# Performance work log

Hardware: AMD Instinct MI355X
Metric: run time of the kernel (lower is better)

## Reference

```python
"""Hybrid parallel-branch decoder trunk (Griffin-style gated merge of four causal token mixers).

Inputs:
  x          (BATCH, SEQ, D_MODEL) float32 residual stream
  norm_g     (DEPTH, D_MODEL)               pre-mixer RMSNorm gains
  w_in       (DEPTH, D_MODEL, IN_COLS)      single combined input projection (all branches + merge gates)
  pool_w     (DEPTH, N_GROUPS, GROUP_W, GROUP_W)  per-group linear map of the pooling mixer
  pool_scale (DEPTH, BRANCH_W)              per-channel scale of the pooling mixer
  conv_w     (DEPTH, CONV_K, BRANCH_W)      depthwise conv (width 31) of the Conformer module
  conv_b     (DEPTH, BRANCH_W)
  conv_ln_g, conv_ln_b (DEPTH, BRANCH_W)    channel LayerNorm after the depthwise conv
  sgu_ln_g, sgu_ln_b   (DEPTH, BRANCH_W)    LayerNorm on the gMLP v half
  sgu_w      (DEPTH, N_GROUPS, CHUNK, CHUNK) per-group causal position-mixing matrices
  sgu_b      (DEPTH, N_GROUPS, CHUNK)       per-position bias of the spatial gating unit
  sc_w       (DEPTH, SHORT_K, BRANCH_W)     depthwise width-3 short conv
  w_branch   (DEPTH, N_BRANCH, BRANCH_W, D_MODEL) per-branch projection to D_MODEL
  w_o        (DEPTH, D_MODEL, D_MODEL)      single output projection after the gated merge
  final_g    (D_MODEL,)                     final RMSNorm gain
Output: (BATCH, SEQ, D_MODEL)
"""
import jax, jax.numpy as jnp
from jax import lax

D_MODEL = 1024
BATCH = 32
SEQ = 2048
DEPTH = 2

N_BRANCH = 4
BRANCH_W = D_MODEL // 2
N_GROUPS = 4
GROUP_W = BRANCH_W // N_GROUPS
POOL_WINDOWS = (2, 4, 8, 16)
CONV_K = 31
SHORT_K = 3
CHUNK = 128
N_PIECES = 12
N_BRANCH_COLS = N_PIECES * BRANCH_W
IN_COLS = N_BRANCH_COLS + N_BRANCH * D_MODEL
RMS_EPS = 1e-6
LN_EPS = 1e-5


def rms_norm(x, g):
    xf = x.astype(jnp.float32)
    y = xf * lax.rsqrt(jnp.mean(xf * xf, axis=-1, keepdims=True) + RMS_EPS)
    return (y * g.astype(jnp.float32)).astype(x.dtype)


def layer_norm(x, g, b):
    xf = x.astype(jnp.float32)
    mu = jnp.mean(xf, axis=-1, keepdims=True)
    var = jnp.mean(jnp.square(xf - mu), axis=-1, keepdims=True)
    y = (xf - mu) * lax.rsqrt(var + LN_EPS)
    return (y * g.astype(jnp.float32) + b.astype(jnp.float32)).astype(x.dtype)


def causal_dwconv(x, w):
    k, c = w.shape
    return lax.conv_general_dilated(
        x, w[:, None, :].astype(x.dtype), window_strides=(1,), padding=[(k - 1, 0)],
        dimension_numbers=("NWC", "WIO", "NWC"), feature_group_count=c)


def pool_mixer(xa, pool_w, pool_scale):
    b, s, _ = xa.shape
    xf = xa.astype(jnp.float32)
    csum = jnp.cumsum(xf, axis=1)
    t = jnp.arange(1, s + 1, dtype=jnp.float32)
    groups = []
    for j, win in enumerate(POOL_WINDOWS):
        cj = csum[..., j * GROUP_W:(j + 1) * GROUP_W]
        prev = jnp.pad(cj, ((0, 0), (win, 0), (0, 0)))[:, :s]
        mean = (cj - prev) / jnp.minimum(t, float(win))[None, :, None]
        groups.append(mean - xf[..., j * GROUP_W:(j + 1) * GROUP_W])
    pooled = jnp.stack(groups, axis=2)
    mixed = jnp.einsum("bsgc,gcd->bsgd", pooled, pool_w.astype(jnp.float32))
    return (mixed.reshape(b, s, BRANCH_W) * pool_scale.astype(jnp.float32)).astype(xa.dtype)


def conformer_conv(a, gb, conv_w, conv_b, ln_g, ln_b):
    y = a * jax.nn.sigmoid(gb)
    y = causal_dwconv(y, conv_w) + conv_b.astype(y.dtype)
    return jax.nn.silu(layer_norm(y, ln_g, ln_b))


def spatial_gating(u, v, ln_g, ln_b, sgu_w, sgu_b):
    b, s, _ = u.shape
    v = layer_norm(v, ln_g, ln_b).reshape(b, s // CHUNK, CHUNK, N_GROUPS, GROUP_W)
    mask = jnp.tril(jnp.ones((CHUNK, CHUNK), dtype=v.dtype))
    ws = sgu_w.astype(v.dtype) * mask[None]
    sp = jnp.einsum("gts,bnsgc->bntgc", ws, v) + sgu_b.T.astype(v.dtype)[None, None, :, :, None]
    return u * sp.reshape(b, s, BRANCH_W)


def short_gated_conv(bg, cg, xs, sc_w):
    return bg * causal_dwconv(cg * xs, sc_w)


def setup_inputs(seed: int = 0) -> dict:
    key = jax.random.key(seed)
    ks = jax.random.split(key, 20)
    f32 = jnp.float32
    nrm = lambda k, shape, scale: jax.random.normal(k, shape, f32) * scale
    return {
        "x": jax.random.normal(ks[0], (BATCH, SEQ, D_MODEL), f32),
        "norm_g": 1.0 + nrm(ks[1], (DEPTH, D_MODEL), 0.02),
        "w_in": nrm(ks[2], (DEPTH, D_MODEL, IN_COLS), D_MODEL ** -0.5),
        "pool_w": nrm(ks[3], (DEPTH, N_GROUPS, GROUP_W, GROUP_W), GROUP_W ** -0.5),
        "pool_scale": 1.0 + nrm(ks[4], (DEPTH, BRANCH_W), 0.02),
        "conv_w": nrm(ks[5], (DEPTH, CONV_K, BRANCH_W), CONV_K ** -0.5),
        "conv_b": nrm(ks[6], (DEPTH, BRANCH_W), 0.01),
        "conv_ln_g": 1.0 + nrm(ks[7], (DEPTH, BRANCH_W), 0.02),
        "conv_ln_b": nrm(ks[8], (DEPTH, BRANCH_W), 0.01),
        "sgu_ln_g": 1.0 + nrm(ks[9], (DEPTH, BRANCH_W), 0.02),
        "sgu_ln_b": nrm(ks[10], (DEPTH, BRANCH_W), 0.01),
        "sgu_w": nrm(ks[11], (DEPTH, N_GROUPS, CHUNK, CHUNK), CHUNK ** -0.5),
        "sgu_b": 1.0 + nrm(ks[12], (DEPTH, N_GROUPS, CHUNK), 0.01),
        "sc_w": nrm(ks[13], (DEPTH, SHORT_K, BRANCH_W), SHORT_K ** -0.5),
        "w_branch": nrm(ks[14], (DEPTH, N_BRANCH, BRANCH_W, D_MODEL), BRANCH_W ** -0.5),
        "w_o": nrm(ks[15], (DEPTH, D_MODEL, D_MODEL), D_MODEL ** -0.5),
        "final_g": 1.0 + nrm(ks[16], (D_MODEL,), 0.02),
    }


def reference(x, norm_g, w_in, pool_w, pool_scale, conv_w, conv_b, conv_ln_g, conv_ln_b,
              sgu_ln_g, sgu_ln_b, sgu_w, sgu_b, sc_w, w_branch, w_o, final_g):
    b, s, d = x.shape
    for l in range(DEPTH):
        h = rms_norm(x, norm_g[l])
        proj = jnp.einsum("bsd,dk->bsk", h, w_in[l].astype(h.dtype))
        (p_x, p_gate, c_a, c_b, c_gate, g_u, g_v, g_gate,
         s_b, s_c, s_x, s_gate) = jnp.split(proj[..., :N_BRANCH_COLS], N_PIECES, axis=-1)
        merge_gates = jax.nn.sigmoid(proj[..., N_BRANCH_COLS:].reshape(b, s, N_BRANCH, d))

        z_pool = pool_mixer(p_x, pool_w[l], pool_scale[l]) * jax.nn.silu(p_gate)
        z_conv = conformer_conv(c_a, c_b, conv_w[l], conv_b[l], conv_ln_g[l], conv_ln_b[l]) * jax.nn.silu(c_gate)
        z_sgu = spatial_gating(g_u, g_v, sgu_ln_g[l], sgu_ln_b[l], sgu_w[l], sgu_b[l]) * jax.nn.silu(g_gate)
        z_sc = short_gated_conv(s_b, s_c, s_x, sc_w[l]) * jax.nn.silu(s_gate)

        z = jnp.stack([z_pool, z_conv, z_sgu, z_sc], axis=2)
        branch_out = jnp.einsum("bsnc,ncd->bsnd", z, w_branch[l].astype(z.dtype))
        merged = jnp.sum(merge_gates * branch_out, axis=2)
        x = x + jnp.einsum("bsd,de->bse", merged, w_o[l].astype(merged.dtype))
    return rms_norm(x, final_g)
```

## Files before the change

### kernel.hip

```cpp
#include <hip/hip_runtime.h>
#include <hip/hip_cooperative_groups.h>
#include <cstdio>
namespace cg = cooperative_groups;

#ifndef MULTI_LAUNCH
#define MULTI_LAUNCH 0
#endif

#ifndef REP_N
#define REP_N 1
#endif
#ifndef REP_A
#define REP_A 1
#endif
#ifndef REP_B
#define REP_B 1
#endif
#ifndef REP_C
#define REP_C 1
#endif
#define REP_M0 1
#define REP_M1 1
#define REP_M2 1
#define REP_M3 1
// ... 19 lines not shown
    unsigned long long o_win, o_wb, o_wo, o_pw, o_sw, o_h, o_z, o_bar, o_proj;
};

__device__ __forceinline__ int otid() { int t = threadIdx.x; asm volatile("" : "+v"(t)); return t; }
__device__ __forceinline__ unsigned cvt_pk_bf16(float lo, float hi) { unsigned r; asm volatile("v_cvt_pk_bf16_f32 %0, %1, %2" : "=v"(r) : "v"(lo), "v"(hi)); return r; }
__device__ __forceinline__ bf16_t f2bf(float f) { unsigned u = __float_as_uint(f); u += 0x7FFFu + ((u >> 16) & 1u); return (bf16_t)(u >> 16); }
__device__ __forceinline__ void unpack8(const u32x4 v, float (&f)[8]) {
    f[0] = __uint_as_float(v.x << 16); f[1] = __uint_as_float(v.x & 0xffff0000u); f[2] = __uint_as_float(v.y << 16); f[3] = __uint_as_float(v.y & 0xffff0000u);
    f[4] = __uint_as_float(v.z << 16); f[5] = __uint_as_float(v.z & 0xffff0000u); f[6] = __uint_as_float(v.w << 16); f[7] = __uint_as_float(v.w & 0xffff0000u);
}
__device__ __forceinline__ u32x4 pack8(const float (&f)[8]) { u32x4 r; r.x = cvt_pk_bf16(f[0], f[1]); r.y = cvt_pk_bf16(f[2], f[3]); r.z = cvt_pk_bf16(f[4], f[5]); r.w = cvt_pk_bf16(f[6], f[7]); return r; }
__device__ __forceinline__ void unpack4(const u32x2 v, float (&f)[4]) { f[0] = __uint_as_float(v.x << 16); f[1] = __uint_as_float(v.x & 0xffff0000u); f[2] = __uint_as_float(v.y << 16); f[3] = __uint_as_float(v.y & 0xffff0000u); }
__device__ __forceinline__ float sigm(float x) { return __builtin_amdgcn_rcpf(1.0f + __expf(-x)); }
__device__ __forceinline__ float silu(float x) { return x * sigm(x); }
__device__ __forceinline__ void load8f(const float* p, float (&f)[8]) { const f32x4 a = *(const f32x4*)p, b = *(const f32x4*)(p + 4); f[0] = a[0]; f[1] = a[1]; f[2] = a[2]; f[3] = a[3]; f[4] = b[0]; f[5] = b[1]; f[6] = b[2]; f[7] = b[3]; }
__device__ __forceinline__ float wave_sum(float v) {
#pragma unroll
    for (int o = 32; o >= 1; o >>= 1) v += __shfl_xor(v, o);
    return v;
}
__device__ __forceinline__ u32x2 tr_read(unsigned lds_addr) { u32x2 r; asm volatile("ds_read_b64_tr_b16 %0, %1\n\ts_waitcnt lgkmcnt(0)" : "=&v"(r) : "v"(lds_addr) : "memory"); return r; }

namespace pg8 {
constexpr int BM = 256, BK = 64, HALF = 128, HTB = HALF * BK * 2, STAGE_BYTES = 8 * HTB, NXCD = 8, WGM = 8;
__device__ __forceinline__ int lds_byte(int r, int c) { const int st = (r >> 4) * 2 + (c >> 5), rr = r & 15, cc = c & 31, ob = rr * 64 + cc * 2; return st * 1024 + (ob ^ (((ob >> 9) & 1) << 5)); }
__device__ __forceinline__ void stage_rc(int b, int& R, int& C) { const int st = b / 1024, sb = b % 1024, swz = sb ^ (((sb >> 9) & 1) << 5); R = (st >> 1) * 16 + swz / 64; C = (st & 1) * 32 + (swz % 64) / 2; }
__device__ __forceinline__ int perm32(int rho) { const int n = rho >> 4, i = rho & 15; return 8 * (i >> 2) + 4 * n + (i & 3); }

struct Unit { int pm, pn, br; };
struct Gemm { const bf16_t* A; const bf16_t* Bt; };

template <int NM, int NN, int NBR>
struct Order {
    int G, c;
    __device__ __forceinline__ bool next(int i, Unit& u) const {
        constexpr int nwg = NM * NN;
        const int ti = i / NBR;
        const long L = (long)ti * G + c; if (L >= nwg) return false;
        int wgid = (int)L; { constexpr int q = nwg / NXCD, r = nwg % NXCD; const int xcd = wgid % NXCD, off = wgid / NXCD; wgid = (xcd < r ? xcd * (q + 1) : r * (q + 1) + (xcd - r) * q) + off; }
        constexpr int nig = WGM * NN; const int gid = wgid / nig, fm = gid * WGM, gsz = (NM - fm) < WGM ? (NM - fm) : WGM;
        u.pm = fm + ((wgid % nig) % gsz); u.pn = (wgid % nig) / gsz; u.br = i % NBR; return true;
    }
};

struct EpiProj {
    static constexpr bool PERM = true;
    static __device__ __forceinline__ bool zero_after(const Unit&) { return true; }
    bf16_t* O; bf16_t* G;
    __device__ __forceinline__ void operator()(f32x4 (&acc)[2][2][4][2], const Unit& u, int wr, int wc, int fr_, int fq) const {
        int fr = fr_; asm volatile("" : "+v"(fr));
        if (u.pn < GATE0 / BM) {
            const int row0 = u.pm * BM + wr * 64 + fr, col0 = (u.pn & 1) * BM + wc * 32 + 8 * fq;
            bf16_t* Op = O + (size_t)(u.pn >> 1) * TS * BWID;
#pragma unroll
            for (int ai = 0; ai < 2; ++ai)
#pragma unroll
                for (int m = 0; m < 4; ++m) { bf16_t* rowp = Op + (size_t)(row0 + ai * HALF + m * 16) * BWID + col0;
#pragma unroll
                    for (int bj = 0; bj < 2; ++bj) { const f32x4 v0 = acc[ai][bj][m][0], v1 = acc[ai][bj][m][1];
                        u32x4 w; w.x = cvt_pk_bf16(v0[0], v0[1]); w.y = cvt_pk_bf16(v0[2], v0[3]); w.z = cvt_pk_bf16(v1[0], v1[1]); w.w = cvt_pk_bf16(v1[2], v1[3]);
                        __builtin_nontemporal_store(w, (u32x4*)(rowp + bj * HALF)); } }
        } else {
            bf16_t* gb = G + ((size_t)u.pm * 16 + (u.pn - GATE0 / BM)) * 65536 + (((wr * 4 + wc) * 4 + fq) * 16 + fr) * 8;
#pragma unroll
            for (int ai = 0; ai < 2; ++ai)
#pragma unroll
                for (int m = 0; m < 4; ++m)
#pragma unroll
                    for (int bj = 0; bj < 2; ++bj) { const f32x4 v0 = acc[ai][bj][m][0], v1 = acc[ai][bj][m][1];
                        u32x4 w; w.x = cvt_pk_bf16(v0[0], v0[1]); w.y = cvt_pk_bf16(v0[2], v0[3]); w.z = cvt_pk_bf16(v1[0], v1[1]); w.w = cvt_pk_bf16(v1[2], v1[3]);
                        __builtin_nontemporal_store(w, (u32x4*)(gb + ((ai * 4 + m) * 2 + bj) * 4096)); }
        }
    }
};
struct EpiGate {
    static constexpr bool PERM = true;
    static __device__ __forceinline__ bool zero_after(const Unit& u) { return u.br == 3; }
    const bf16_t* G; bf16_t* merged;
    __device__ __forceinline__ void operator()(f32x4 (&acc)[2][2][4][2], const Unit& u, int wr, int wc, int fr_, int fq) const {
        int fr = fr_; asm volatile("" : "+v"(fr));
        const int lrow0 = wr * 64 + fr, lcol0 = wc * 32 + 8 * fq;
        const int br = u.br;
        const bf16_t* gp0 = G + ((size_t)u.pm * 16 + br * 4 + u.pn) * 65536 + (((wr * 4 + wc) * 4 + fq) * 16 + fr) * 8;
        bf16_t* mp0 = merged + ((size_t)u.pm * BM + lrow0) * DM + u.pn * BM + lcol0;
        const bool lastb = (br == 3);
        {
            u32x4 gc[2][4][2];
#pragma unroll
            for (int ai = 0; ai < 2; ++ai)
#pragma unroll
                for (int m = 0; m < 4; ++m)
#pragma unroll
                    for (int bj = 0; bj < 2; ++bj) gc[ai][m][bj] = *(const u32x4*)(gp0 + ((ai * 4 + m) * 2 + bj) * 4096);
#pragma unroll
            for (int ai = 0; ai < 2; ++ai)
#pragma unroll
                for (int m = 0; m < 4; ++m)
#pragma unroll
                    for (int bj = 0; bj < 2; ++bj) {
                        float a[8]; unpack8(gc[ai][m][bj], a);
#pragma unroll
                        for (int j = 0; j < 4; ++j) { acc[ai][bj][m][0][j] *= sigm(a[j]); acc[ai][bj][m][1][j] *= sigm(a[4 + j]); }
                        if (lastb) { const f32x4 v0 = acc[ai][bj][m][0], v1 = acc[ai][bj][m][1];
                            u32x4 w; w.x = cvt_pk_bf16(v0[0], v0[1]); w.y = cvt_pk_bf16(v0[2], v0[3]); w.z = cvt_pk_bf16(v1[0], v1[1]); w.w = cvt_pk_bf16(v1[2], v1[3]);
                            *(u32x4*)(mp0 + (size_t)(ai * HALF + m * 16) * DM + bj * HALF) = w; }
                    }
        }
        asm volatile("" ::: "memory");
        if (!lastb) {
            u32x4 gn[2][4][2];
#pragma unroll
            for (int ai = 0; ai < 2; ++ai)
#pragma unroll
                for (int m = 0; m < 4; ++m)
#pragma unroll
                    for (int bj = 0; bj < 2; ++bj) gn[ai][m][bj] = *(const u32x4*)(gp0 + 4 * 65536 + ((ai * 4 + m) * 2 + bj) * 4096);
#pragma unroll
            for (int ai = 0; ai < 2; ++ai)
#pragma unroll
                for (int m = 0; m < 4; ++m)
#pragma unroll
                    for (int bj = 0; bj < 2; ++bj) {
                        float b[8]; unpack8(gn[ai][m][bj], b);
#pragma unroll
                        for (int j = 0; j < 4; ++j) { acc[ai][bj][m][0][j] *= (1.0f + __expf(-b[j])); acc[ai][bj][m][1][j] *= (1.0f + __expf(-b[4 + j])); }
                    }
        }
    }
};
struct EpiRes {
    static constexpr bool PERM = false;
    static __device__ __forceinline__ bool zero_after(const Unit&) { return true; }
    const float* res; float* C; int ldc;
    __device__ __forceinline__ void operator()(const f32x4 (&acc)[2][2][4][2], const Unit& u, int wr, int wc, int fr_, int fq) const {
        int fr = fr_; asm volatile("" : "+v"(fr));
        const int row0 = u.pm * BM + wr * 64 + fr, col0 = u.pn * BM + wc * 32 + 4 * fq;
#pragma unroll
        for (int ai = 0; ai < 2; ++ai)
#pragma unroll
            for (int m = 0; m < 4; ++m) { const size_t off = (size_t)(row0 + ai * HALF + m * 16) * ldc + col0;
                f32x4 rv[2][2];
#pragma unroll
                for (int bj = 0; bj < 2; ++bj)
#pragma unroll
                    for (int n = 0; n < 2; ++n) rv[bj][n] = *(const f32x4*)(res + off + bj * HALF + n * 16);
#pragma unroll
                for (int bj = 0; bj < 2; ++bj)
#pragma unroll
                    for (int n = 0; n < 2; ++n) *(f32x4*)(C + off + bj * HALF + n * 16) = acc[ai][bj][m][n] + rv[bj][n]; }
    }
};

template <int K, size_t A_BR, size_t B_BR, class Epi, class Sched>
__device__ __forceinline__ void gemm_phase(LAS unsigned char* lds, const Gemm g, const Sched& S, const Epi& E) {
    const int tid = otid(), wid = __builtin_amdgcn_readfirstlane(tid >> 6), lane = tid & 63, wr = wid >> 2, wc = wid & 3, fr = lane & 15, fq = lane >> 4;
    constexpr int nt = K / BK;
    unsigned voffA[2], voffB[2];
#pragma unroll
    for (int i = 0; i < 2; ++i) { int R, C; stage_rc(tid * 16 + i * 8192, R, C); const int Rb = Epi::PERM ? ((R & ~31) + perm32(R & 31)) : R;
        voffA[i] = (unsigned)(R * K + C) * 2u; voffB[i] = (unsigned)(Rb * K + C) * 2u; }
    constexpr size_t kstep = (size_t)(BK * 2);
    constexpr size_t hstep = (size_t)HALF * K * 2;
    constexpr size_t tstep = 2 * hstep;
    const unsigned ldsw = (unsigned)wid * 1024u;
    const int aoff = lds_byte(wr * 64 + fr, fq * 8), boff = lds_byte(wc * 32 + fr, fq * 8);
#define PG8_SA(b, h) (((b) * 2 + (h)) * HTB)
#define PG8_SB(b, h) ((4 + (b) * 2 + (h)) * HTB)
#define PG8_STAGE(bufoff, gbase, voff) do { _Pragma("unroll") for (int _i = 0; _i < 2; ++_i) \
        __builtin_amdgcn_global_load_lds((const unsigned*)((const char*)(gbase) + (voff)[_i]), (LAS unsigned*)(lds + (bufoff) + ldsw + _i * 8192), 16, 0, 0); } while (0)
#define PG8_LDA(dst, b, h) do { _Pragma("unroll") for (int m = 0; m < 4; ++m) _Pragma("unroll") for (int k = 0; k < 2; ++k) dst[m][k] = *(const LAS bf16x8*)(lds + PG8_SA(b, h) + aoff + m * 2048 + k * 1024); } while (0)
#define PG8_LDB(dst, b, h) do { _Pragma("unroll") for (int n = 0; n < 2; ++n) _Pragma("unroll") for (int k = 0; k < 2; ++k) dst[n][k] = *(const LAS bf16x8*)(lds + PG8_SB(b, h) + boff + n * 2048 + k * 1024); } while (0)
#define PG8_MMA(ai, bj, At, Bt) do { __builtin_amdgcn_s_setprio(1); _Pragma("unroll") for (int m = 0; m < 4; ++m) _Pragma("unroll") for (int n = 0; n < 2; ++n) _Pragma("unroll") for (int k = 0; k < 2; ++k) \
        acc[ai][bj][m][n] = __builtin_amdgcn_mfma_f32_16x16x32_bf16(Bt[n][k], At[m][k], acc[ai][bj][m][n], 0, 0, 0); __builtin_amdgcn_s_setprio(0); } while (0)
#define PG8_WAIT_V(n) asm volatile("s_waitcnt vmcnt(" #n ")" ::: "memory")
#define PG8_WAIT_L(n) asm volatile("s_waitcnt lgkmcnt(" #n ")" ::: "memory")
#define PG8_BAR __builtin_amdgcn_s_barrier()
#define PG8_SCHED __builtin_amdgcn_sched_barrier(0)
    Unit cur, nxt; int ui = 0;
    if (!S.next(0, cur)) return;
    f32x4 acc[2][2][4][2];
#pragma unroll
    for (int a = 0; a < 2; ++a)
#pragma unroll
        for (int b = 0; b < 2; ++b)
#pragma unroll
            for (int m = 0; m < 4; ++m)
#pragma unroll
                for (int n = 0; n < 2; ++n) acc[a][b][m][n] = (f32x4){0.f, 0.f, 0.f, 0.f};
    bf16x8 At[4][2], B0[2][2], B1[2][2];
    const char* cA = (const char*)g.A + (size_t)cur.pm * tstep + (size_t)cur.br * A_BR; const char* cB = (const char*)g.Bt + (size_t)cur.pn * tstep + (size_t)cur.br * B_BR;
    PG8_STAGE(PG8_SB(0, 0), cB, voffB); PG8_STAGE(PG8_SA(0, 0), cA, voffA); PG8_STAGE(PG8_SB(0, 1), cB + hstep, voffB); PG8_STAGE(PG8_SA(0, 1), cA + hstep, voffA);
    if (wr == 1) PG8_BAR;
    PG8_WAIT_V(4); PG8_BAR;
    PG8_STAGE(PG8_SB(1, 0), cB + kstep, voffB); PG8_STAGE(PG8_SA(1, 0), cA + kstep, voffA); PG8_STAGE(PG8_SB(1, 1), cB + hstep + kstep, voffB);
    PG8_WAIT_V(6); PG8_BAR;
    for (;;) {
        const bool has_next = S.next(ui + 1, nxt);
        const char* nA = has_next ? (const char*)g.A + (size_t)nxt.pm * tstep + (size_t)nxt.br * A_BR : cA; const char* nB = has_next ? (const char*)g.Bt + (size_t)nxt.pn * tstep + (size_t)nxt.br * B_BR : cB;
        for (int t = 0; t < nt; t += 2) {
            const bool last = (t == nt - 2);
            const char* a1 = cA + (size_t)(t + 1) * kstep;
            const char* a2 = last ? nA : cA + (size_t)(t + 2) * kstep; const char* b2 = last ? nB : cB + (size_t)(t + 2) * kstep;
            const char* a3 = a2 + kstep; const char* b3 = b2 + kstep;
            PG8_LDB(B0, 0, 0); PG8_SCHED; PG8_LDA(At, 0, 0); PG8_STAGE(PG8_SA(1, 1), a1 + hstep, voffA);
            PG8_WAIT_L(8); PG8_BAR; PG8_WAIT_L(0); PG8_MMA(0, 0, At, B0); PG8_BAR; PG8_SCHED;
            PG8_LDB(B1, 0, 1); PG8_STAGE(PG8_SB(0, 0), b2, voffB);
            PG8_BAR; PG8_WAIT_L(0); PG8_MMA(0, 1, At, B1); PG8_BAR;
            PG8_LDA(At, 0, 1); PG8_STAGE(PG8_SA(0, 0), a2, voffA);
            PG8_BAR; PG8_WAIT_L(0); PG8_MMA(1, 0, At, B0); PG8_BAR; PG8_SCHED;
            PG8_STAGE(PG8_SB(0, 1), b2 + hstep, voffB);
            PG8_WAIT_V(6); PG8_BAR; PG8_MMA(1, 1, At, B1); PG8_BAR;
            PG8_LDB(B0, 1, 0); PG8_SCHED; PG8_LDA(At, 1, 0); PG8_STAGE(PG8_SA(0, 1), a2 + hstep, voffA);
            PG8_WAIT_L(8); PG8_BAR; PG8_WAIT_L(0); PG8_MMA(0, 0, At, B0); PG8_BAR; PG8_SCHED;
            PG8_LDB(B1, 1, 1); PG8_STAGE(PG8_SB(1, 0), b3, voffB);
            PG8_BAR; PG8_WAIT_L(0); PG8_MMA(0, 1, At, B1); PG8_BAR;
            PG8_LDA(At, 1, 1); PG8_STAGE(PG8_SA(1, 0), a3, voffA);
            PG8_BAR; PG8_WAIT_L(0); PG8_MMA(1, 0, At, B0); PG8_BAR; PG8_SCHED;
            PG8_STAGE(PG8_SB(1, 1), b3 + hstep, voffB);
            PG8_WAIT_V(6); PG8_BAR; PG8_MMA(1, 1, At, B1); PG8_BAR;
        }
        E(acc, cur, wr, wc, fr, fq);
        if (!has_next) break;
        if (Epi::zero_after(cur))
#pragma unroll
        for (int a = 0; a < 2; ++a)
#pragma unroll
            for (int b = 0; b < 2; ++b)
#pragma unroll
                for (int m = 0; m < 4; ++m)
#pragma unroll
                    for (int n = 0; n < 2; ++n) acc[a][b][m][n] = (f32x4){0.f, 0.f, 0.f, 0.f};
        cur = nxt; cA = nA; cB = nB; ++ui;
    }
    PG8_WAIT_V(0);
    if (wr == 0) PG8_BAR;
    PG8_BAR;
#undef PG8_SA
#undef PG8_SB
#undef PG8_STAGE
#undef PG8_LDA
#undef PG8_LDB
#undef PG8_MMA
#undef PG8_WAIT_V
#undef PG8_WAIT_L
#undef PG8_BAR
#undef PG8_SCHED
}
}

__device__ __forceinline__ void transpose_tile(const float* __restrict__ src, int R, int C, bf16_t* __restrict__ dst, int tr, int tc, LAS float* sm) {
    const int tid = otid();
#pragma unroll
    for (int i = 0; i < 8; ++i) { const int idx = tid + 512 * i, r = idx >> 6, c = idx & 63; sm[r * 65 + c] = src[(size_t)(tr * 64 + r) * C + tc * 64 + c]; }
    __syncthreads();
#pragma unroll
    for (int i = 0; i < 8; ++i) { const int idx = tid + 512 * i, c = idx >> 6, r = idx & 63; dst[(size_t)(tc * 64 + c) * R + tr * 64 + r] = f2bf(sm[r * 65 + c]); }
    __syncthreads();
}
__device__ void phase_prep(const Params& p, LAS unsigned char* lds) {
    LAS float* sm = (LAS float*)lds;
    bf16_t* win = (bf16_t*)(p.ws + p.o_win); bf16_t* wb = (bf16_t*)(p.ws + p.o_wb); bf16_t* wo = (bf16_t*)(p.ws + p.o_wo); bf16_t* pw = (bf16_t*)(p.ws + p.o_pw); bf16_t* sw = (bf16_t*)(p.ws + p.o_sw);
    constexpr int T_WIN = 16 * 160, T_WB = 8 * 16, T_WO = 16 * 16, T_PW = 4;
    constexpr int N0 = DEPTH * T_WIN, N1 = N0 + 8 * T_WB, N2 = N1 + DEPTH * T_WO, N3 = N2 + 8 * T_PW;
    for (int i = blockIdx.x; i < N3; i += gridDim.x) {
        if (i < N0) { const int l = i / T_WIN, t = i % T_WIN; transpose_tile(p.in[2] + (size_t)l * DM * INC, DM, INC, win + (size_t)l * DM * INC, t / 160, t % 160, sm); }
        else if (i < N1) { const int j = i - N0, m = j / T_WB, t = j % T_WB; transpose_tile(p.in[14] + (size_t)m * BWID * DM, BWID, DM, wb + (size_t)m * BWID * DM, t / 16, t % 16, sm); }
        else if (i < N2) { const int j = i - N1, l = j / T_WO, t = j % T_WO; transpose_tile(p.in[15] + (size_t)l * DM * DM, DM, DM, wo + (size_t)l * DM * DM, t / 16, t % 16, sm); }
        else { const int j = i - N2, m = j / T_PW, t = j % T_PW; transpose_tile(p.in[3] + (size_t)m * 128 * 128, 128, 128, pw + (size_t)m * 128 * 128, t / 2, t % 2, sm); }
    }
    const float* sgw = p.in[11];
    for (int i = blockIdx.x * 512 + otid(); i < DEPTH * 4 * 128 * 128; i += gridDim.x * 512) { const int s = i & 127, t = (i >> 7) & 127; sw[i] = (s <= t) ? f2bf(sgw[i]) : (bf16_t)0; }
}

__device__ void phase_norm_bf16(const float* __restrict__ xin, const float* __restrict__ g, bf16_t* __restrict__ h, int rows) {
    const int tid = otid(), lane = tid & 63, w = tid >> 6;
    float gv[2][8];
    load8f(g + 8 * lane, gv[0]); load8f(g + 512 + 8 * lane, gv[1]);
    for (int row = blockIdx.x * 8 + w; row < rows; row += gridDim.x * 8) {
        const float* xr = xin + (size_t)row * DM + 8 * lane;
        float v[2][8]; load8f(xr, v[0]); load8f(xr + 512, v[1]);
        float ss = 0.f;
#pragma unroll
        for (int i = 0; i < 2; ++i)
#pragma unroll
            for (int j = 0; j < 8; ++j) ss += v[i][j] * v[i][j];
        ss = wave_sum(ss);
        const float r = rsqrtf(ss * (1.0f / 1024.0f) + 1e-6f);
#pragma unroll
        for (int i = 0; i < 2; ++i) { float o[8];
#pragma unroll
            for (int j = 0; j < 8; ++j) o[j] = v[i][j] * r * gv[i][j];
            *(u32x4*)(h + (size_t)row * DM + 512 * i + 8 * lane) = pack8(o); }
    }
}
__device__ void phase_norm_final(float* __restrict__ x, const float* __restrict__ g, int rows) {
    const int tid = otid(), lane = tid & 63, w = tid >> 6;
    float gv[2][8];
    load8f(g + 8 * lane, gv[0]); load8f(g + 512 + 8 * lane, gv[1]);
    for (int row = blockIdx.x * 8 + w; row < rows; row += gridDim.x * 8) {
        float* xr = x + (size_t)row * DM + 8 * lane;
        float v[2][8]; load8f(xr, v[0]); load8f(xr + 512, v[1]);
        float ss = 0.f;
#pragma unroll
        for (int i = 0; i < 2; ++i)
#pragma unroll
            for (int j = 0; j < 8; ++j) ss += v[i][j] * v[i][j];
        ss = wave_sum(ss);
        const float r = rsqrtf(ss * (1.0f / 1024.0f) + 1e-6f);
#pragma unroll
        for (int i = 0; i < 2; ++i) {
            f32x4 a, b;
#pragma unroll
            for (int j = 0; j < 4; ++j) { a[j] = v[i][j] * r * gv[i][j]; b[j] = v[i][4 + j] * r * gv[i][4 + j]; }
            *(f32x4*)(xr + 512 * i) = a; *(f32x4*)(xr + 512 * i + 4) = b; }
    }
}

#define PO(k) ((size_t)(k) * TS * BWID)
__device__ void mix_sc(const Params& p, int l, const bf16_t* __restrict__ proj, bf16_t* __restrict__ z3, int r0, int pos0) {
    const int tid = otid(), lane = tid & 63, w = tid >> 6, c0 = lane * 8;
    const float* scw = p.in[13] + (size_t)l * 3 * BWID + c0;
    float w0[8], w1[8], w2[8]; load8f(scw, w0); load8f(scw + BWID, w1); load8f(scw + 2 * BWID, w2);
    const int r = r0 + 16 * w, pos = pos0 + 16 * w;
    float p2[8], p1[8];
    if (pos > 0) {
        float a[8], b[8];
        unpack8(*(const u32x4*)(proj + (size_t)(r - 2) * BWID + PO(9) + c0), a); unpack8(*(const u32x4*)(proj + (size_t)(r - 2) * BWID + PO(10) + c0), b);
#pragma unroll
        for (int j = 0; j < 8; ++j) p2[j] = a[j] * b[j];
        unpack8(*(const u32x4*)(proj + (size_t)(r - 1) * BWID + PO(9) + c0), a); unpack8(*(const u32x4*)(proj + (size_t)(r - 1) * BWID + PO(10) + c0), b);
#pragma unroll
        for (int j = 0; j < 8; ++j) p1[j] = a[j] * b[j];
    } else {
#pragma unroll
        for (int j = 0; j < 8; ++j) { p2[j] = 0.f; p1[j] = 0.f; }
    }
#pragma unroll 4
    for (int jj = 0; jj < 16; ++jj) {
        const bf16_t* pr = proj + (size_t)(r + jj) * BWID + c0;
        float vb[8], vc[8], vx[8], vg[8], o[8];
        unpack8(*(const u32x4*)(pr + PO(8)), vb); unpack8(*(const u32x4*)(pr + PO(9)), vc); unpack8(*(const u32x4*)(pr + PO(10)), vx); unpack8(*(const u32x4*)(pr + PO(11)), vg);
#pragma unroll
        for (int j = 0; j < 8; ++j) { const float cur = vc[j] * vx[j]; const float cv = w0[j] * p2[j] + w1[j] * p1[j] + w2[j] * cur; o[j] = vb[j] * cv * silu(vg[j]); p2[j] = p1[j]; p1[j] = cur; }
        *(u32x4*)(z3 + (size_t)(r + jj) * BWID + c0) = pack8(o);
    }
}

__device__ void mix_conv(const Params& p, int l, const bf16_t* __restrict__ proj, bf16_t* __restrict__ z1, int r0, int pos0, LAS unsigned char* lds) {
    const int tid = otid(), lane = tid & 63, w = tid >> 6, c0 = lane * 8;
    LAS unsigned char* Y = lds; LAS unsigned char* W = lds + 94 * VP;
    const float* cw = p.in[5] + (size_t)l * 31 * BWID;
    for (int i = tid; i < 31 * 64; i += 512) { const int k = i >> 6, cgp = i & 63; float f[8]; load8f(cw + k * BWID + cgp * 8, f); *(LAS u32x4*)(W + k * 1024 + cgp * 16) = pack8(f); }
    float bias[8], lng[8], lnb[8];
    load8f(p.in[6] + (size_t)l * BWID + c0, bias); load8f(p.in[7] + (size_t)l * BWID + c0, lng); load8f(p.in[8] + (size_t)l * BWID + c0, lnb);
// ... 192 lines not shown
        else if (br == 1) for (int rr = 0; rr < REP_M1; ++rr) { mix_conv(p, l, proj, z + zs, r0, pos0, lds); __syncthreads(); }
        else if (br == 2) for (int rr = 0; rr < REP_M2; ++rr) { mix_sgu(p, l, proj, z + 2 * zs, r0, lds); __syncthreads(); }
        else for (int rr = 0; rr < REP_M3; ++rr) { mix_sc(p, l, proj, z + 3 * zs, r0, pos0); __syncthreads(); }
    }
}

#define XB_TMO      128
#define XB_XCNT(j)  (256  + 64 * (j))
#define XB_XSUB(j)  (1280 + 64 * (j))
#define XB_XGEN(j)  (2304 + 64 * (j))
#define XB_TOP      3328
#define XB_TOPGEN   3392
#define XCD_BAR_WORDS 3456
#define XB_SPIN_CAP (1u << 20)
__device__ __forceinline__ unsigned xb_ld(unsigned* p)              { return __hip_atomic_load(p, __ATOMIC_RELAXED, __HIP_MEMORY_SCOPE_AGENT); }
__device__ __forceinline__ unsigned xb_add(unsigned* p, unsigned v) { return __hip_atomic_fetch_add(p, v, __ATOMIC_RELAXED, __HIP_MEMORY_SCOPE_AGENT); }
__device__ __forceinline__ unsigned xb_xcc_id() { return (unsigned)__builtin_amdgcn_s_getreg((3 << 11) | 20) & 0xFu; }
#define XB_SPIN(cond, bar) do { unsigned _sp = 0; while (cond) { __builtin_amdgcn_s_sleep(1); \
    if ((++_sp & 255u) == 0u) { if (xb_ld(&(bar)[XB_TMO])) break; if (_sp > XB_SPIN_CAP) { atomicAdd(&(bar)[XB_TMO], 1u); break; } } } } while (0)
struct XcdBarrier { unsigned* bar; unsigned x; volatile LAS unsigned* st; };
__device__ __forceinline__ XcdBarrier xcd_barrier_post(unsigned* bar, volatile LAS unsigned* st) {
    XcdBarrier b; b.bar = bar; b.x = xb_xcc_id(); b.st = st;
    if (threadIdx.x == 0) (void)xb_add(&bar[XB_XCNT(b.x)], 1u);
    return b;
}
__device__ __forceinline__ void xcd_barrier_complete(unsigned* bar, unsigned x, unsigned& nloc, unsigned& nx) {
    const unsigned G = gridDim.x * gridDim.y * gridDim.z;
    unsigned sum, cnt, mine, sp = 0u;
    for (;;) {
        sum = 0u; cnt = 0u; mine = 0u;
#pragma unroll
        for (unsigned j = 0; j < 16; ++j) { const unsigned c = xb_ld(&bar[XB_XCNT(j)]); sum += c; cnt += (c > 0u) ? 1u : 0u; mine = (j == x) ? c : mine; }
        if (sum == G) break;
        __builtin_amdgcn_s_sleep(1);
        if ((++sp & 255u) == 0u) { if (xb_ld(&bar[XB_TMO])) break; if (sp > XB_SPIN_CAP) { atomicAdd(&bar[XB_TMO], 1u); break; } }
    }
    nloc = mine > 0u ? mine : 1u; nx = cnt > 0u ? cnt : 1u;
}
__device__ __forceinline__ void xcd_barrier(const XcdBarrier& b) {
    asm volatile("s_waitcnt vmcnt(0)" ::: "memory");
    __syncthreads();
    if (threadIdx.x == 0) {
        unsigned* bar = b.bar;
        __builtin_amdgcn_s_waitcnt(0);
        unsigned nloc = b.st[0], nx = b.st[1];
        if (nloc == 0u) { xcd_barrier_complete(bar, b.x, nloc, nx); b.st[0] = nloc; b.st[1] = nx; }
        const unsigned old = xb_add(&bar[XB_XSUB(b.x)], 1u);
        const unsigned gen = old / nloc;
        if (old + 1u == (gen + 1u) * nloc) {
            __builtin_amdgcn_fence(__ATOMIC_RELEASE, "agent");
            asm volatile("s_waitcnt vmcnt(0)" ::: "memory");
            const unsigned og = xb_add(&bar[XB_TOP], 1u);
            const unsigned tg = og / nx;
            if (og + 1u == (tg + 1u) * nx) xb_add(&bar[XB_TOPGEN], 1u);
            else XB_SPIN(xb_ld(&bar[XB_TOPGEN]) == tg, bar);
            __builtin_amdgcn_fence(__ATOMIC_ACQUIRE, "agent");
            xb_add(&bar[XB_XGEN(b.x)], 1u);
            asm volatile("s_waitcnt vmcnt(0)" ::: "memory");
        } else {
            XB_SPIN(xb_ld(&bar[XB_XGEN(b.x)]) == gen, bar);
            __builtin_amdgcn_fence(__ATOMIC_ACQUIRE, "agent");
            asm volatile("s_waitcnt vmcnt(0)" ::: "memory");
        }
    }
    __syncthreads();
}

__global__ void __launch_bounds__(512) mk_forward(Params p) {
    extern __shared__ __attribute__((aligned(16))) unsigned char lds_raw[];
    LAS unsigned char* lds = (LAS unsigned char*)lds_raw;
    cg::grid_group grid = cg::this_grid();
    volatile LAS unsigned* stw = (volatile LAS unsigned*)(lds + LDS_BYTES - 16);
    if (threadIdx.x == 0) { stw[0] = 0u; stw[1] = 0u; }
    __syncthreads();
    const XcdBarrier xbar = xcd_barrier_post((unsigned*)(p.ws + p.o_bar), stw);
    int ph = 0;
#define PHASE_ON (ph >= p.ph_lo && ph < p.ph_hi)
#ifndef XSYNC
#define XSYNC 0
#endif
#define PHASE_END do { if (PHASE_ON && ph + 1 < p.ph_hi) { if (ph == 0) grid.sync(); else xcd_barrier(xbar); for (int xs = 0; xs < XSYNC; ++xs) xcd_barrier(xbar); } ++ph; } while (0)
    constexpr int ts = TS;
    bf16_t* win = (bf16_t*)(p.ws + p.o_win); bf16_t* wb = (bf16_t*)(p.ws + p.o_wb); bf16_t* wo = (bf16_t*)(p.ws + p.o_wo);
    bf16_t* h = (bf16_t*)(p.ws + p.o_h); bf16_t* z = (bf16_t*)(p.ws + p.o_z); bf16_t* proj = (bf16_t*)(p.ws + p.o_proj);
    bf16_t* merged = h;

    if (PHASE_ON) phase_prep(p, lds);
    PHASE_END;
#pragma unroll 1
    for (int l = 0; l < DEPTH; ++l) {
        const float* xin = (l == 0) ? p.in[0] : p.out;
#pragma unroll 1
        for (int s = 0; s < NS; ++s) {
            const size_t tok0 = (size_t)s * ts;
            if (PHASE_ON) for (int rep = 0; rep < REP_N; ++rep) phase_norm_bf16(xin + tok0 * DM, p.in[1] + (size_t)l * DM, h, ts);
            PHASE_END;
            if (PHASE_ON) for (int rep = 0; rep < REP_A; ++rep) { pg8::Gemm g{h, win + (size_t)l * DM * INC}; pg8::Order<TS / 256, INC / 256, 1> S{(int)gridDim.x, (int)blockIdx.x}; pg8::EpiProj E{proj, proj + (size_t)TS * PP}; pg8::gemm_phase<DM, 0, 0>(lds, g, S, E); }
            PHASE_END;
            if (PHASE_ON) for (int rep = 0; rep < REP_B; ++rep) phase_mix(p, l, proj, z, lds);
            PHASE_END;
            if (PHASE_ON) for (int rep = 0; rep < REP_C; ++rep) { pg8::Gemm g{z, wb + (size_t)l * 4 * BWID * DM}; pg8::Order<TS / 256, DM / 256, 4> S{(int)gridDim.x, (int)blockIdx.x};
                pg8::EpiGate E{proj + (size_t)TS * PP, merged}; pg8::gemm_phase<BWID, (size_t)TS * BWID * 2, (size_t)BWID * DM * 2>(lds, g, S, E); }
            PHASE_END;
            if (PHASE_ON) { pg8::Gemm g{merged, wo + (size_t)l * DM * DM}; pg8::Order<TS / 256, DM / 256, 1> S{(int)gridDim.x, (int)blockIdx.x};
                pg8::EpiRes E{xin + tok0 * DM, p.out + tok0 * DM, DM}; pg8::gemm_phase<DM, 0, 0>(lds, g, S, E); }
            PHASE_END;
        }
    }
    if (PHASE_ON) phase_norm_final(p.out, p.in[16], NTOK);
    PHASE_END;
}

extern "C" void kernel_launch(void* const* d_in, const int* in_sizes, int n_in, void* d_out, int out_size, void* d_ws, size_t ws_size, hipStream_t stream) {
    static int grid = 0;
    if (grid == 0) {
        int dev = 0, cus = 0, per_cu = 0;
        hipGetDevice(&dev); hipDeviceGetAttribute(&cus, hipDeviceAttributeMultiprocessorCount, dev);
        if (hipFuncSetAttribute((const void*)mk_forward, hipFuncAttributeMaxDynamicSharedMemorySize, LDS_BYTES) != hipSuccess) { fprintf(stderr, "hipFuncSetAttribute failed\n"); grid = -1; return; }
        if (hipOccupancyMaxActiveBlocksPerMultiprocessor(&per_cu, (const void*)mk_forward, 512, LDS_BYTES) != hipSuccess || per_cu < 1) { fprintf(stderr, "occupancy query: %d\n", per_cu); per_cu = 1; }
        (void)hipGetLastError();
        grid = cus * per_cu;
    }
    if (grid < 0) return;
    Params p{};
    for (int i = 0; i < 17; ++i) p.in[i] = (const float*)d_in[i];
    p.out = (float*)d_out; p.ws = (unsigned char*)d_ws;
    p.ns = NS; p.ts = TS;
    size_t o = 0;
    p.o_win = o; o += (size_t)DEPTH * DM * INC * 2;
    p.o_wb = o; o += (size_t)DEPTH * 4 * BWID * DM * 2;
    p.o_wo = o; o += (size_t)DEPTH * DM * DM * 2;
    p.o_pw = o; o += (size_t)DEPTH * 4 * 128 * 128 * 2;
    p.o_sw = o; o += (size_t)DEPTH * 4 * 128 * 128 * 2;
    p.o_bar = o; o += 16384;
    p.o_h = o; o += (size_t)p.ts * DM * 2;
    p.o_z = o; o += 4 * (size_t)p.ts * BWID * 2;
    p.o_proj = o; o += (size_t)p.ts * INC * 2;
    if (o > ws_size) { fprintf(stderr, "kernel_launch: workspace too small: need %zu, have %zu\n", o, ws_size); return; }
    const int nph = 1 + DEPTH * NS * 5 + 1;
    if (hipMemsetAsync((char*)d_ws + p.o_bar, 0, 16384, stream) != hipSuccess) { fprintf(stderr, "kernel_launch: memset failed\n"); return; }
#if MULTI_LAUNCH
    for (int ph = 0; ph < nph; ++ph) { p.ph_lo = ph; p.ph_hi = ph + 1; hipLaunchKernelGGL(mk_forward, dim3(grid), dim3(512), LDS_BYTES, stream, p); }
#else
    p.ph_lo = 0; p.ph_hi = nph;
    void* args[] = {&p};
    hipError_t e = hipLaunchCooperativeKernel((const void*)mk_forward, dim3(grid), dim3(512), args, LDS_BYTES, stream);
    if (e != hipSuccess) fprintf(stderr, "cooperative launch failed: %s (grid %d)\n", hipGetErrorString(e), grid);
#endif
}
```

Measured before the change: 4.938 ms.

## Fold layer-0 norm into prep, pipeline weight transpose and gate-epilogue loads

The first layer's RMSNorm for all tokens moves into the prep phase. This removes NS grid-wide barriers at the cost of a full-token h buffer. The prep transpose is rewritten to prefetch the next tile's vector loads while the current tile is written out through LDS, with 16-byte packed stores. The gate epilogue now interleaves its global gate loads with the sigmoid multiplies so load latency overlaps compute.

```diff
diff --git a/kernel.hip b/kernel.hip
--- a/kernel.hip
+++ b/kernel.hip
@@ -125,50 +125,30 @@
         const int lrow0 = wr * 64 + fr, lcol0 = wc * 32 + 8 * fq;
         const int br = u.br;
         const bf16_t* gp0 = G + ((size_t)u.pm * 16 + br * 4 + u.pn) * 65536 + (((wr * 4 + wc) * 4 + fq) * 16 + fr) * 8;
-        bf16_t* mp0 = merged + ((size_t)u.pm * BM + lrow0) * DM + u.pn * BM + lcol0;
         const bool lastb = (br == 3);
-        {
-            u32x4 gc[2][4][2];
-#pragma unroll
-            for (int ai = 0; ai < 2; ++ai)
-#pragma unroll
-                for (int m = 0; m < 4; ++m)
-#pragma unroll
-                    for (int bj = 0; bj < 2; ++bj) gc[ai][m][bj] = *(const u32x4*)(gp0 + ((ai * 4 + m) * 2 + bj) * 4096);
-#pragma unroll
-            for (int ai = 0; ai < 2; ++ai)
-#pragma unroll
-                for (int m = 0; m < 4; ++m)
-#pragma unroll
-                    for (int bj = 0; bj < 2; ++bj) {
-                        float a[8]; unpack8(gc[ai][m][bj], a);
-#pragma unroll
-                        for (int j = 0; j < 4; ++j) { acc[ai][bj][m][0][j] *= sigm(a[j]); acc[ai][bj][m][1][j] *= sigm(a[4 + j]); }
-                        if (lastb) { const f32x4 v0 = acc[ai][bj][m][0], v1 = acc[ai][bj][m][1];
-                            u32x4 w; w.x = cvt_pk_bf16(v0[0], v0[1]); w.y = cvt_pk_bf16(v0[2], v0[3]); w.z = cvt_pk_bf16(v1[0], v1[1]); w.w = cvt_pk_bf16(v1[2], v1[3]);
-                            *(u32x4*)(mp0 + (size_t)(ai * HALF + m * 16) * DM + bj * HALF) = w; }
-                    }
-        }
+        u32x4 t0[4][2], t1[4][2], t2[2][2];
+#define GLD(dst, doff, base, ai, m0, cnt) do { _Pragma("unroll") for (int m = 0; m < (cnt); ++m) _Pragma("unroll") for (int bj = 0; bj < 2; ++bj) dst[(doff) + m][bj] = *(const u32x4*)((base) + (((ai) * 4 + (m0) + m) * 2 + bj) * 4096); } while (0)
+#define GMUL1(src, ai) do { _Pragma("unroll") for (int m = 0; m < 4; ++m) _Pragma("unroll") for (int bj = 0; bj < 2; ++bj) { float a[8]; unpack8(src[m][bj], a); \
+            _Pragma("unroll") for (int j = 0; j < 4; ++j) { acc[ai][bj][m][0][j] *= sigm(a[j]); acc[ai][bj][m][1][j] *= sigm(a[4 + j]); } \
+            if (lastb) { const f32x4 v0 = acc[ai][bj][m][0], v1 = acc[ai][bj][m][1]; u32x4 w; w.x = cvt_pk_bf16(v0[0], v0[1]); w.y = cvt_pk_bf16(v0[2], v0[3]); w.z = cvt_pk_bf16(v1[0], v1[1]); w.w = cvt_pk_bf16(v1[2], v1[3]); \
+                *(u32x4*)(merged + ((size_t)u.pm * BM + lrow0 + (ai) * HALF + m * 16) * DM + u.pn * BM + lcol0 + bj * HALF) = w; } } } while (0)
+#define GMUL2(src, soff, ai, m0, cnt) do { _Pragma("unroll") for (int m = 0; m < (cnt); ++m) _Pragma("unroll") for (int bj = 0; bj < 2; ++bj) { float b[8]; unpack8(src[(soff) + m][bj], b); \
+            _Pragma("unroll") for (int j = 0; j < 4; ++j) { acc[ai][bj][(m0) + m][0][j] *= (1.0f + __expf(-b[j])); acc[ai][bj][(m0) + m][1][j] *= (1.0f + __expf(-b[4 + j])); } } } while (0)
+        const bf16_t* gnp = lastb ? gp0 : gp0 + 4 * 65536;
+        GLD(t0, 0, gp0, 0, 0, 4); GLD(t1, 0, gp0, 1, 0, 4); GLD(t2, 0, gnp, 0, 0, 2);
         asm volatile("" ::: "memory");
-        if (!lastb) {
-            u32x4 gn[2][4][2];
-#pragma unroll
-            for (int ai = 0; ai < 2; ++ai)
-#pragma unroll
-                for (int m = 0; m < 4; ++m)
-#pragma unroll
-                    for (int bj = 0; bj < 2; ++bj) gn[ai][m][bj] = *(const u32x4*)(gp0 + 4 * 65536 + ((ai * 4 + m) * 2 + bj) * 4096);
-#pragma unroll
-            for (int ai = 0; ai < 2; ++ai)
-#pragma unroll
-                for (int m = 0; m < 4; ++m)
-#pragma unroll
-                    for (int bj = 0; bj < 2; ++bj) {
-                        float b[8]; unpack8(gn[ai][m][bj], b);
-#pragma unroll
-                        for (int j = 0; j < 4; ++j) { acc[ai][bj][m][0][j] *= (1.0f + __expf(-b[j])); acc[ai][bj][m][1][j] *= (1.0f + __expf(-b[4 + j])); }
-                    }
-        }
+        GMUL1(t0, 0);
+        asm volatile("" ::: "memory");
+        GLD(t0, 0, gnp, 0, 2, 2); GLD(t0, 2, gnp, 1, 0, 2);
+        asm volatile("" ::: "memory");
+        GMUL1(t1, 1);
+        asm volatile("" ::: "memory");
+        GLD(t1, 0, gnp, 1, 2, 2);
+        asm volatile("" ::: "memory");
+        if (!lastb) { GMUL2(t2, 0, 0, 0, 2); GMUL2(t0, 0, 0, 2, 2); GMUL2(t0, 2, 1, 0, 2); GMUL2(t1, 0, 1, 2, 2); }
+#undef GLD
+#undef GMUL1
+#undef GMUL2
     }
 };
 struct EpiRes {
@@ -291,28 +271,43 @@
 }
 }
 
-__device__ __forceinline__ void transpose_tile(const float* __restrict__ src, int R, int C, bf16_t* __restrict__ dst, int tr, int tc, LAS float* sm) {
-    const int tid = otid();
-#pragma unroll
-    for (int i = 0; i < 8; ++i) { const int idx = tid + 512 * i, r = idx >> 6, c = idx & 63; sm[r * 65 + c] = src[(size_t)(tr * 64 + r) * C + tc * 64 + c]; }
-    __syncthreads();
-#pragma unroll
-    for (int i = 0; i < 8; ++i) { const int idx = tid + 512 * i, c = idx >> 6, r = idx & 63; dst[(size_t)(tc * 64 + c) * R + tr * 64 + r] = f2bf(sm[r * 65 + c]); }
-    __syncthreads();
+__device__ void phase_norm_bf16(const float* __restrict__ xin, const float* __restrict__ g, bf16_t* __restrict__ h, int rows);
+struct TJob { const float* src; bf16_t* dst; int R, C, tr, tc; };
+__device__ __forceinline__ TJob prep_job(const Params& p, int i) {
+    bf16_t* win = (bf16_t*)(p.ws + p.o_win); bf16_t* wb = (bf16_t*)(p.ws + p.o_wb); bf16_t* wo = (bf16_t*)(p.ws + p.o_wo); bf16_t* pw = (bf16_t*)(p.ws + p.o_pw);
+    constexpr int T_WIN = 16 * 160, T_WB = 8 * 16, T_WO = 16 * 16, T_PW = 4;
+    constexpr int N0 = DEPTH * T_WIN, N1 = N0 + 8 * T_WB, N2 = N1 + DEPTH * T_WO;
+    TJob j;
+    if (i < N0) { const int l = i / T_WIN, t = i % T_WIN; j.src = p.in[2] + (size_t)l * DM * INC; j.dst = win + (size_t)l * DM * INC; j.R = DM; j.C = INC; j.tr = t / 160; j.tc = t % 160; }
+    else if (i < N1) { const int k = i - N0, m = k / T_WB, t = k % T_WB; j.src = p.in[14] + (size_t)m * BWID * DM; j.dst = wb + (size_t)m * BWID * DM; j.R = BWID; j.C = DM; j.tr = t / 16; j.tc = t % 16; }
+    else if (i < N2) { const int k = i - N1, l = k / T_WO, t = k % T_WO; j.src = p.in[15] + (size_t)l * DM * DM; j.dst = wo + (size_t)l * DM * DM; j.R = DM; j.C = DM; j.tr = t / 16; j.tc = t % 16; }
+    else { const int k = i - N2, m = k / T_PW, t = k % T_PW; j.src = p.in[3] + (size_t)m * 128 * 128; j.dst = pw + (size_t)m * 128 * 128; j.R = 128; j.C = 128; j.tr = t / 2; j.tc = t % 2; }
+    return j;
 }
 __device__ void phase_prep(const Params& p, LAS unsigned char* lds) {
     LAS float* sm = (LAS float*)lds;
-    bf16_t* win = (bf16_t*)(p.ws + p.o_win); bf16_t* wb = (bf16_t*)(p.ws + p.o_wb); bf16_t* wo = (bf16_t*)(p.ws + p.o_wo); bf16_t* pw = (bf16_t*)(p.ws + p.o_pw); bf16_t* sw = (bf16_t*)(p.ws + p.o_sw);
-    constexpr int T_WIN = 16 * 160, T_WB = 8 * 16, T_WO = 16 * 16, T_PW = 4;
-    constexpr int N0 = DEPTH * T_WIN, N1 = N0 + 8 * T_WB, N2 = N1 + DEPTH * T_WO, N3 = N2 + 8 * T_PW;
-    for (int i = blockIdx.x; i < N3; i += gridDim.x) {
-        if (i < N0) { const int l = i / T_WIN, t = i % T_WIN; transpose_tile(p.in[2] + (size_t)l * DM * INC, DM, INC, win + (size_t)l * DM * INC, t / 160, t % 160, sm); }
-        else if (i < N1) { const int j = i - N0, m = j / T_WB, t = j % T_WB; transpose_tile(p.in[14] + (size_t)m * BWID * DM, BWID, DM, wb + (size_t)m * BWID * DM, t / 16, t % 16, sm); }
-        else if (i < N2) { const int j = i - N1, l = j / T_WO, t = j % T_WO; transpose_tile(p.in[15] + (size_t)l * DM * DM, DM, DM, wo + (size_t)l * DM * DM, t / 16, t % 16, sm); }
-        else { const int j = i - N2, m = j / T_PW, t = j % T_PW; transpose_tile(p.in[3] + (size_t)m * 128 * 128, 128, 128, pw + (size_t)m * 128 * 128, t / 2, t % 2, sm); }
-    }
-    const float* sgw = p.in[11];
-    for (int i = blockIdx.x * 512 + otid(); i < DEPTH * 4 * 128 * 128; i += gridDim.x * 512) { const int s = i & 127, t = (i >> 7) & 127; sw[i] = (s <= t) ? f2bf(sgw[i]) : (bf16_t)0; }
+    const int tid = otid();
+    constexpr int NT = DEPTH * 16 * 160 + 8 * 8 * 16 + DEPTH * 16 * 16 + 8 * 4;
+    const int lr = tid >> 4, lc = (tid & 15) * 4;
+    f32x4 v0, v1;
+    int i = blockIdx.x;
+    if (i < NT) { const TJob j = prep_job(p, i); const float* sp = j.src + (size_t)(j.tr * 64 + lr) * j.C + j.tc * 64 + lc; v0 = *(const f32x4*)sp; v1 = *(const f32x4*)(sp + (size_t)32 * j.C); }
+    for (; i < NT; i += gridDim.x) {
+        const TJob j = prep_job(p, i);
+#pragma unroll
+        for (int e = 0; e < 4; ++e) { sm[lr * 65 + lc + e] = v0[e]; sm[(lr + 32) * 65 + lc + e] = v1[e]; }
+        __syncthreads();
+        const int in = i + gridDim.x;
+        if (in < NT) { const TJob jn = prep_job(p, in); const float* sp = jn.src + (size_t)(jn.tr * 64 + lr) * jn.C + jn.tc * 64 + lc; v0 = *(const f32x4*)sp; v1 = *(const f32x4*)(sp + (size_t)32 * jn.C); }
+        { const int c = tid >> 3, r8 = (tid & 7) * 8; float o[8];
+#pragma unroll
+          for (int e = 0; e < 8; ++e) o[e] = sm[(r8 + e) * 65 + c];
+          *(u32x4*)(j.dst + (size_t)(j.tc * 64 + c) * j.R + j.tr * 64 + r8) = pack8(o); }
+        __syncthreads();
+    }
+    const float* sgw = p.in[11]; bf16_t* sw = (bf16_t*)(p.ws + p.o_sw);
+    for (int k = blockIdx.x * 512 + tid; k < DEPTH * 4 * 128 * 128; k += gridDim.x * 512) { const int s_ = k & 127, t = (k >> 7) & 127; sw[k] = (s_ <= t) ? f2bf(sgw[k]) : (bf16_t)0; }
+    phase_norm_bf16(p.in[0], p.in[1], (bf16_t*)(p.ws + p.o_h), NTOK);
 }
 
 __device__ void phase_norm_bf16(const float* __restrict__ xin, const float* __restrict__ g, bf16_t* __restrict__ h, int rows) {
@@ -671,8 +666,7 @@
 #define PHASE_END do { if (PHASE_ON && ph + 1 < p.ph_hi) { if (ph == 0) grid.sync(); else xcd_barrier(xbar); for (int xs = 0; xs < XSYNC; ++xs) xcd_barrier(xbar); } ++ph; } while (0)
     constexpr int ts = TS;
     bf16_t* win = (bf16_t*)(p.ws + p.o_win); bf16_t* wb = (bf16_t*)(p.ws + p.o_wb); bf16_t* wo = (bf16_t*)(p.ws + p.o_wo);
-    bf16_t* h = (bf16_t*)(p.ws + p.o_h); bf16_t* z = (bf16_t*)(p.ws + p.o_z); bf16_t* proj = (bf16_t*)(p.ws + p.o_proj);
-    bf16_t* merged = h;
+    bf16_t* h0 = (bf16_t*)(p.ws + p.o_h); bf16_t* z = (bf16_t*)(p.ws + p.o_z); bf16_t* proj = (bf16_t*)(p.ws + p.o_proj);
 
     if (PHASE_ON) phase_prep(p, lds);
     PHASE_END;
@@ -682,8 +676,9 @@
 #pragma unroll 1
         for (int s = 0; s < NS; ++s) {
             const size_t tok0 = (size_t)s * ts;
-            if (PHASE_ON) for (int rep = 0; rep < REP_N; ++rep) phase_norm_bf16(xin + tok0 * DM, p.in[1] + (size_t)l * DM, h, ts);
-            PHASE_END;
+            bf16_t* h = h0 + tok0 * DM; bf16_t* merged = h;
+            if (l > 0) { if (PHASE_ON) phase_norm_bf16(xin + tok0 * DM, p.in[1] + (size_t)l * DM, h, ts);
+                PHASE_END; }
             if (PHASE_ON) for (int rep = 0; rep < REP_A; ++rep) { pg8::Gemm g{h, win + (size_t)l * DM * INC}; pg8::Order<TS / 256, INC / 256, 1> S{(int)gridDim.x, (int)blockIdx.x}; pg8::EpiProj E{proj, proj + (size_t)TS * PP}; pg8::gemm_phase<DM, 0, 0>(lds, g, S, E); }
             PHASE_END;
             if (PHASE_ON) for (int rep = 0; rep < REP_B; ++rep) phase_mix(p, l, proj, z, lds);
@@ -722,11 +717,11 @@
     p.o_pw = o; o += (size_t)DEPTH * 4 * 128 * 128 * 2;
     p.o_sw = o; o += (size_t)DEPTH * 4 * 128 * 128 * 2;
     p.o_bar = o; o += 16384;
-    p.o_h = o; o += (size_t)p.ts * DM * 2;
+    p.o_h = o; o += (size_t)NTOK * DM * 2;
     p.o_z = o; o += 4 * (size_t)p.ts * BWID * 2;
     p.o_proj = o; o += (size_t)p.ts * INC * 2;
     if (o > ws_size) { fprintf(stderr, "kernel_launch: workspace too small: need %zu, have %zu\n", o, ws_size); return; }
-    const int nph = 1 + DEPTH * NS * 5 + 1;
+    const int nph = 1 + NS * 4 + (DEPTH - 1) * NS * 5 + 1;
     if (hipMemsetAsync((char*)d_ws + p.o_bar, 0, 16384, stream) != hipSuccess) { fprintf(stderr, "kernel_launch: memset failed\n"); return; }
 #if MULTI_LAUNCH
     for (int ph = 0; ph < nph; ++ph) { p.ph_lo = ph; p.ph_hi = ph + 1; hipLaunchKernelGGL(mk_forward, dim3(grid), dim3(512), LDS_BYTES, stream, p); }
```

Result: no change. 4.931 ms, median of 2 (-0.1%).
